# Optimization experiments

Hardware: AMD Instinct MI355X
Metric: run time of the kernel (lower is better)

## Reference

```python
"""Hybrid YOCO-style autoregressive decoder trunk (DEPTH layers, all mixers causal).

Layers 0 .. DEPTH//2-1 (mixer A): gated short convolution y = W_out(B * conv3(C * (W_in x))).
Layers DEPTH//2 .. DEPTH-1 (mixer B): native sparse attention with compressed-block,
selected-block (top-n, gathered) and sliding-window branches, merged by sigmoid gates.
All key/value-side quantities of mixer B (three K/V pairs, compressed block keys/values)
are computed ONCE from the residual stream after the last mixer-A layer and shared by
every mixer-B layer; each B layer owns its query / gate projection and output projection.
Every layer: half-step SwiGLU FFN, token mixer, half-step SwiGLU FFN (macaron); every
sub-layer is wrapped in sandwich RMSNorm and adaLN shift/scale/gate from c.
Positions: ALiBi linear penalties (no rotation) in all attention branches.

Inputs: x (BATCH, SEQ, D_MODEL), c (BATCH, D_MODEL), weights from setup_inputs().
Output: (BATCH, SEQ, D_MODEL).
"""
import jax
import jax.numpy as jnp
from jax import lax

D_MODEL = 1024
BATCH = 8
SEQ = 4096
DEPTH = 4

N_HEADS = 16
HEAD_DIM = D_MODEL // N_HEADS
N_KV_GROUPS = 4
HEADS_PER_GROUP = N_HEADS // N_KV_GROUPS
N_BRANCH = 3
CMP_LEN = 32
CMP_STRIDE = 16
CMP_HIDDEN = 4 * HEAD_DIM
SLC_LEN = 64
SLC_TOP_N = 16
WINDOW = 512
Q_BLOCK = 64
D_FF = 2816
CONV_WIDTH = 3
RMS_EPS = 1e-6
NEG_INF = -1e30
FORCE_SCORE = 1e30


def rms_norm(x, g):
    x32 = x.astype(jnp.float32)
    y = x32 * lax.rsqrt(jnp.mean(x32 * x32, axis=-1, keepdims=True) + RMS_EPS)
    return (y * g.astype(jnp.float32)).astype(x.dtype)


def masked_softmax(s, mask):
    s = jnp.where(mask, s, NEG_INF)
    m = jnp.max(s, axis=-1, keepdims=True)
    e = jnp.where(mask, jnp.exp(s - m), 0.0)
    return e / jnp.maximum(jnp.sum(e, axis=-1, keepdims=True), 1e-30)


def alibi_slopes():
    h = jnp.arange(1, N_HEADS + 1, dtype=jnp.float32)
    return jnp.exp2(-8.0 * h / N_HEADS).reshape(N_KV_GROUPS, HEADS_PER_GROUP)


def modulate_pre(x, g_pre, shift, scale):
    return rms_norm(x, g_pre) * (1.0 + scale[:, None, :]) + shift[:, None, :]


def gated_post_add(x, y, g_post, gate, weight):
    return x + weight * gate[:, None, :] * rms_norm(y, g_post)


def swiglu_ffn(h, w_in, w_out):
    g, u = jnp.split(h @ w_in, 2, axis=-1)
    return (jax.nn.silu(g) * u) @ w_out


def causal_shift(v, n):
    if n == 0:
        return v
    return jnp.pad(v[:, :-n], ((0, 0), (n, 0), (0, 0)))


def short_conv_mixer(h, w_in, conv_w, w_out):
    b_gate, c_gate, u = jnp.split(h @ w_in, 3, axis=-1)
    v = c_gate * u
    y = sum(conv_w[k] * causal_shift(v, CONV_WIDTH - 1 - k) for k in range(CONV_WIDTH))
    return (b_gate * y) @ w_out


def build_shared_kv(x, c, kv_norm_g, kv_ada_w, kv_ada_b, kv_w, cmp_pos, cmp_w1, cmp_w2):
    '''K/V side of every NSA branch, computed once from the residual stream x.'''
    B, S, _ = x.shape
    G, dh = N_KV_GROUPS, HEAD_DIM
    shift, scale = jnp.split(jax.nn.silu(c) @ kv_ada_w + kv_ada_b, 2, axis=-1)
    h = modulate_pre(x, kv_norm_g, shift, scale)
    kv = (h @ kv_w).reshape(B, S, N_BRANCH, 2, G, dh)
    kv = jnp.transpose(kv, (2, 3, 0, 4, 1, 5))
    n_cmp = (S - CMP_LEN) // CMP_STRIDE + 1
    tok = jnp.arange(n_cmp)[:, None] * CMP_STRIDE + jnp.arange(CMP_LEN)[None, :]
    blocks = kv[0][:, :, :, tok] + cmp_pos[:, None, None, None]
    blocks = blocks.reshape(2, B, G, n_cmp, CMP_LEN * dh)
    hid = jax.nn.gelu(jnp.einsum('kbgnf,kfh->kbgnh', blocks, cmp_w1))
    kv_cmp = jnp.einsum('kbgnh,khd->kbgnd', hid, cmp_w2)
    kv_slc = kv[1].reshape(2, B, G, S // SLC_LEN, SLC_LEN, dh)
    kv_win = jnp.pad(kv[2], ((0, 0), (0, 0), (0, 0), (WINDOW, 0), (0, 0)))
    return kv_cmp, kv_slc, kv_win


def nsa_mixer(h, kv_cmp, kv_slc, kv_win, w_in, w_out):
    B, S, _ = h.shape
    G, R, dh = N_KV_GROUPS, HEADS_PER_GROUP, HEAD_DIM
    f32 = jnp.float32
    proj = h @ w_in
    q = proj[..., :N_HEADS * dh].reshape(B, S, G, R, dh) * (dh ** -0.5)
    gates = jax.nn.sigmoid(proj[..., N_HEADS * dh:].astype(f32)).reshape(B, S, N_BRANCH, G, R)
    k_cmp, v_cmp = kv_cmp[0], kv_cmp[1]
    k_slc, v_slc = kv_slc[0], kv_slc[1]
    k_win, v_win = kv_win[0], kv_win[1]
    n_cmp = k_cmp.shape[2]
    n_slc = k_slc.shape[2]
    top_n = min(SLC_TOP_N, n_slc)
    cmp_start = jnp.arange(n_cmp) * CMP_STRIDE
    cmp_end = cmp_start + CMP_LEN - 1
    slc_start = jnp.arange(n_slc) * SLC_LEN
    overlap = ((cmp_start[:, None] < slc_start[None, :] + SLC_LEN)
               & (cmp_end[:, None] >= slc_start[None, :])).astype(f32)
    slopes = alibi_slopes()
    sl5 = slopes[None, :, :, None, None]
    bi = jnp.arange(B)[:, None, None, None]
    gi = jnp.arange(G)[None, :, None, None]
    blk = jnp.arange(n_slc)

    def attend_block(qi):
        q0 = qi * Q_BLOCK
        qb = lax.dynamic_slice_in_dim(q, q0, Q_BLOCK, axis=1)
        t = q0 + jnp.arange(Q_BLOCK)
        d_cmp = t[:, None] - cmp_end[None, :]
        s = jnp.einsum('bqgrd,bgnd->bgrqn', qb, k_cmp, preferred_element_type=f32)
        s = s - sl5 * d_cmp.astype(f32)
        p_cmp = masked_softmax(s, d_cmp >= 0)
        o_cmp = jnp.einsum('bgrqn,bgnd->bqgrd', p_cmp.astype(v_cmp.dtype), v_cmp)
        imp = jnp.einsum('bgrqn,nj->bgqj', p_cmp, overlap)
        cur = t // SLC_LEN
        forced = (blk[None, :] == 0) | (blk[None, :] == cur[:, None]) | (blk[None, :] == cur[:, None] - 1)
        future = slc_start[None, :] > t[:, None]
        imp = jnp.where(forced, FORCE_SCORE, jnp.where(future, NEG_INF, imp))
        _, idx = lax.top_k(imp, top_n)
        k_sel = k_slc[bi, gi, idx]
        v_sel = v_slc[bi, gi, idx]
        d_sel = t[None, None, :, None, None] - (idx[..., None] * SLC_LEN + jnp.arange(SLC_LEN))
        s = jnp.einsum('bqgrd,bgqnld->bgrqnl', qb, k_sel, preferred_element_type=f32)
        s = s - slopes[None, :, :, None, None, None] * d_sel[:, :, None].astype(f32)
        s = s.reshape(B, G, R, Q_BLOCK, top_n * SLC_LEN)
        m_sel = (d_sel >= 0)[:, :, None].reshape(B, G, 1, Q_BLOCK, top_n * SLC_LEN)
        p_sel = masked_softmax(s, m_sel).reshape(B, G, R, Q_BLOCK, top_n, SLC_LEN)
        o_sel = jnp.einsum('bgrqnl,bgqnld->bqgrd', p_sel.astype(v_sel.dtype), v_sel)
        kw = lax.dynamic_slice_in_dim(k_win, q0, WINDOW + Q_BLOCK, axis=2)
        vw = lax.dynamic_slice_in_dim(v_win, q0, WINDOW + Q_BLOCK, axis=2)
        spos = q0 - WINDOW + jnp.arange(WINDOW + Q_BLOCK)
        d_win = t[:, None] - spos[None, :]
        m_win = (d_win >= 0) & (d_win < WINDOW) & (spos[None, :] >= 0)
        s = jnp.einsum('bqgrd,bgkd->bgrqk', qb, kw, preferred_element_type=f32)
        s = s - sl5 * d_win.astype(f32)
        p_win = masked_softmax(s, m_win)
        o_win = jnp.einsum('bgrqk,bgkd->bqgrd', p_win.astype(vw.dtype), vw)
        g = lax.dynamic_slice_in_dim(gates, q0, Q_BLOCK, axis=1)
        o = (g[:, :, 0, :, :, None] * o_cmp.astype(f32)
             + g[:, :, 1, :, :, None] * o_sel.astype(f32)
             + g[:, :, 2, :, :, None] * o_win.astype(f32))
        return o.astype(h.dtype)

    o = lax.map(attend_block, jnp.arange(S // Q_BLOCK))
    o = jnp.moveaxis(o, 0, 1).reshape(B, S, N_HEADS * dh)
    return o @ w_out


def setup_inputs(seed: int = 0) -> dict:
    key = jax.random.key(seed)
    ks = jax.random.split(key, 20)
    f32 = jnp.float32
    D = D_MODEL
    n_a = DEPTH // 2
    n_b = DEPTH - n_a
    kv_cols = N_BRANCH * 2 * N_KV_GROUPS * HEAD_DIM

    def dense(k, shape, fan_in):
        return jax.random.normal(k, shape, f32) * fan_in ** -0.5

    def small(k, shape, s):
        return jax.random.normal(k, shape, f32) * s

    return {
        "x": jax.random.normal(ks[0], (BATCH, SEQ, D), f32),
        "c": jax.random.normal(ks[1], (BATCH, D), f32),
        "ada_w": dense(ks[2], (DEPTH, D, 9 * D), D),
        "ada_b": small(ks[3], (DEPTH, 9 * D), 0.01),
        "norm_g": 1.0 + small(ks[4], (DEPTH, 3, 2, D), 0.05),
        "ffn_w_in": dense(ks[5], (DEPTH, 2, D, 2 * D_FF), D),
        "ffn_w_out": dense(ks[6], (DEPTH, 2, D_FF, D), D_FF),
        "a_w_in": dense(ks[7], (n_a, D, 3 * D), D),
        "a_conv": dense(ks[8], (n_a, CONV_WIDTH, D), CONV_WIDTH),
        "a_w_out": dense(ks[9], (n_a, D, D), D),
        "kv_norm_g": 1.0 + small(ks[10], (D,), 0.05),
        "kv_ada_w": dense(ks[11], (D, 2 * D), D),
        "kv_ada_b": small(ks[12], (2 * D,), 0.01),
        "kv_w": dense(ks[13], (D, kv_cols), D),
        "cmp_pos": small(ks[14], (2, CMP_LEN, HEAD_DIM), 0.1),
        "cmp_w1": dense(ks[15], (2, CMP_LEN * HEAD_DIM, CMP_HIDDEN), CMP_LEN * HEAD_DIM),
        "cmp_w2": dense(ks[16], (2, CMP_HIDDEN, HEAD_DIM), CMP_HIDDEN),
        "b_w_in": dense(ks[17], (n_b, D, N_HEADS * HEAD_DIM + N_BRANCH * N_HEADS), D),
        "b_w_out": dense(ks[18], (n_b, N_HEADS * HEAD_DIM, D), N_HEADS * HEAD_DIM),
    }


def reference(x, c, ada_w, ada_b, norm_g, ffn_w_in, ffn_w_out, a_w_in, a_conv, a_w_out,
              kv_norm_g, kv_ada_w, kv_ada_b, kv_w, cmp_pos, cmp_w1, cmp_w2, b_w_in, b_w_out):
    B = x.shape[0]
    D = x.shape[-1]
    n_a = DEPTH // 2
    kv_cmp = kv_slc = kv_win = None
    for layer in range(DEPTH):
        if layer == n_a:
            kv_cmp, kv_slc, kv_win = build_shared_kv(
                x, c, kv_norm_g, kv_ada_w, kv_ada_b, kv_w, cmp_pos, cmp_w1, cmp_w2)
        mod = (jax.nn.silu(c) @ ada_w[layer] + ada_b[layer]).reshape(B, 3, 3, D)
        g = norm_g[layer]
        h = modulate_pre(x, g[0, 0], mod[:, 0, 0], mod[:, 0, 1])
        y = swiglu_ffn(h, ffn_w_in[layer, 0], ffn_w_out[layer, 0])
        x = gated_post_add(x, y, g[0, 1], mod[:, 0, 2], 0.5)
        h = modulate_pre(x, g[1, 0], mod[:, 1, 0], mod[:, 1, 1])
        if layer < n_a:
            y = short_conv_mixer(h, a_w_in[layer], a_conv[layer], a_w_out[layer])
        else:
            y = nsa_mixer(h, kv_cmp, kv_slc, kv_win, b_w_in[layer - n_a], b_w_out[layer - n_a])
        x = gated_post_add(x, y, g[1, 1], mod[:, 1, 2], 1.0)
        h = modulate_pre(x, g[2, 0], mod[:, 2, 0], mod[:, 2, 1])
        y = swiglu_ffn(h, ffn_w_in[layer, 1], ffn_w_out[layer, 1])
        x = gated_post_add(x, y, g[2, 1], mod[:, 2, 2], 0.5)
    return x
```

## Files before the change

kernel.hip:

```cpp
#include <hip/hip_runtime.h>
#include <hip/hip_cooperative_groups.h>
#include <cstdio>
#include <cstdint>
namespace cg = cooperative_groups;
namespace pg8 {
#define PG8_LAS __attribute__((address_space(3)))
typedef unsigned short bf16_t;
typedef short bf16x8 __attribute__((ext_vector_type(8)));
typedef float f32x4 __attribute__((ext_vector_type(4)));
typedef unsigned u32x4 __attribute__((ext_vector_type(4)));
constexpr int BM = 256, BK = 64, HALF = 128, HTB = HALF * BK * 2  , STAGE_BYTES = 8 * HTB, NXCD = 8, WGM = 8;

__host__ __device__ __forceinline__ int lds_byte(int r, int c) { const int st = (r >> 4) * 2 + (c >> 5), rr = r & 15, cc = c & 31, ob = rr * 64 + cc * 2; return st * 1024 + (ob ^ (((ob >> 9) & 1) << 5)); }
__host__ __device__ __forceinline__ void stage_rc(int b, int& R, int& C) { const int st = b / 1024, sb = b % 1024, swz = sb ^ (((sb >> 9) & 1) << 5); R = (st >> 1) * 16 + swz / 64; C = (st & 1) * 32 + (swz % 64) / 2; }
__host__ __device__ __forceinline__ int perm32(int rho) { const int n = rho >> 4, i = rho & 15; return 8 * (i >> 2) + 4 * n + (i & 3); }

struct Unit { int pm, pn; };
struct Gemm { const bf16_t* A; const bf16_t* Bt; int M, N, K, lda; };

struct StaticOrder {
    int nM, nN, nwg, G, c;
    __host__ __device__ void init(int M, int N, int G_, int c_) { nM = M / BM; nN = N / BM; nwg = nM * nN; G = G_; c = c_; }
    __host__ __device__ bool next(int i, Unit& u) const {
        const long L = (long)i * G + c; if (L >= nwg) return false;
// ... 90 lines not shown
            PG8_WAIT_V(8); PG8_WAIT_L(0); PG8_BAR; PG8_MMA(1, 0, At, B0); PG8_MMA(1, 1, At, B1); PG8_BAR; PG8_SCHED;
            } else {
            PG8_LDB(B0, 0, 0); PG8_SCHED; PG8_LDA(At, 0, 0); PG8_STAGE(PG8_SA(1, 1), a1 + hstepA, voffA);
            PG8_WAIT_L(8); PG8_BAR; PG8_WAIT_L(0); PG8_MMA(0, 0, At, B0); PG8_BAR; PG8_SCHED;
            PG8_LDB(B1, 0, 1); PG8_STAGE(PG8_SB(0, 0), b2, voffB);
            PG8_BAR; PG8_WAIT_L(0); PG8_MMA(0, 1, At, B1); PG8_BAR;
            PG8_LDA(At, 0, 1); PG8_STAGE(PG8_SA(0, 0), a2, voffA);
            PG8_BAR; PG8_WAIT_L(0); PG8_MMA(1, 0, At, B0); PG8_BAR; PG8_SCHED;
            PG8_STAGE(PG8_SB(0, 1), b2 + hstepB, voffB);
            PG8_WAIT_V(6); PG8_BAR; PG8_MMA(1, 1, At, B1); PG8_BAR;
            PG8_LDB(B0, 1, 0); PG8_SCHED; PG8_LDA(At, 1, 0); PG8_STAGE(PG8_SA(0, 1), a2 + hstepA, voffA);
            PG8_WAIT_L(8); PG8_BAR; PG8_WAIT_L(0); PG8_MMA(0, 0, At, B0); PG8_BAR; PG8_SCHED;
            PG8_LDB(B1, 1, 1); PG8_STAGE(PG8_SB(1, 0), b3, voffB);
            PG8_BAR; PG8_WAIT_L(0); PG8_MMA(0, 1, At, B1); PG8_BAR;
            PG8_LDA(At, 1, 1); PG8_STAGE(PG8_SA(1, 0), a3, voffA);
            PG8_BAR; PG8_WAIT_L(0); PG8_MMA(1, 0, At, B0); PG8_BAR; PG8_SCHED;
            PG8_STAGE(PG8_SB(1, 1), b3 + hstepB, voffB);
            PG8_WAIT_V(6); PG8_BAR; PG8_MMA(1, 1, At, B1); PG8_BAR;
            }
        }
        if constexpr (ALIGN_EPI) { if (wr == 0) PG8_BAR; }
        if constexpr (!Epi::AFTER_DRAIN) { E(acc, cur, wr, wc, fr, fq); S.done(cur); }
        if (!has_next) break;
#pragma unroll
        for (int a = 0; a < 2; ++a)
#pragma unroll
            for (int b = 0; b < 2; ++b)
#pragma unroll
                for (int m = 0; m < 4; ++m)
#pragma unroll
                    for (int n = 0; n < 2; ++n) acc[a][b][m][n] = (f32x4){0.f, 0.f, 0.f, 0.f};
        cur = nxt; cA = nA; cB = nB; ++ui;
        if constexpr (ALIGN_EPI) { if (wr == 1) PG8_BAR; }
    }
    PG8_WAIT_V(0);
    if constexpr (!ALIGN_EPI) { if (wr == 0) PG8_BAR; }
    PG8_BAR;
    if constexpr (Epi::AFTER_DRAIN) { E.fused(acc, cur, wr, wc, fr, fq, lds, wid, lane); S.done(cur); }
#undef PG8_SA
#undef PG8_SB
#undef PG8_STAGE
#undef PG8_LDA
#undef PG8_LDB
#undef PG8_MMA
#undef PG8_WAIT_V
#undef PG8_WAIT_L
#undef PG8_BAR
#undef PG8_SCHED
}
}
#define LAS __attribute__((address_space(3)))
using pg8::bf16_t; using pg8::bf16x8; using pg8::f32x4; using pg8::u32x4; using pg8::cvt_pk_bf16;
typedef float f32x16 __attribute__((ext_vector_type(16)));
typedef unsigned u32x2 __attribute__((ext_vector_type(2)));
typedef float f32x2 __attribute__((ext_vector_type(2)));

constexpr int T = 32768, D = 1024, FF = 2816, SEQ = 4096, NBATCH = 8;
constexpr int NPH = 45;
constexpr float EPS = 1e-6f, LOG2E = 1.4426950408889634f;
constexpr size_t MiB = 1u << 20;
constexpr size_t WS_FIN = 0;
constexpr size_t WS_FOUT = WS_FIN + 88 * MiB;
constexpr size_t WS_AIN = WS_FOUT + 44 * MiB;
constexpr size_t WS_AOUT = WS_AIN + 12 * MiB;
constexpr size_t WS_KVW = WS_AOUT + 4 * MiB;
constexpr size_t WS_CW1 = WS_KVW + 3 * MiB;
constexpr size_t WS_BIN = WS_CW1 + 2 * MiB;
constexpr size_t WS_BOUT = WS_BIN + 5 * MiB;
constexpr size_t WS_MOD = WS_BOUT + 4 * MiB;
constexpr size_t WS_KVMOD = WS_MOD + 4ull * 8 * 9216 * 4;
constexpr size_t WS_CBIAS = WS_KVMOD + 8ull * 2048 * 4;
constexpr size_t WS_H = WS_MOD + 2 * MiB;
constexpr size_t WS_HID = WS_H + 64 * MiB;
constexpr size_t WS_Y = WS_HID + 176 * MiB;
constexpr size_t WS_PART = WS_Y + 64 * MiB;
constexpr size_t WS_GATES = WS_PART + 2 * MiB;
constexpr size_t WS_KC = WS_GATES + 6 * MiB;
constexpr size_t WS_KS = WS_KC + 33 * MiB;
constexpr size_t WS_KW = WS_KS + 16 * MiB;
constexpr size_t WS_VST = WS_KW + 16 * MiB;
constexpr size_t WS_VWT = WS_VST + 16 * MiB;
constexpr size_t WS_HIDC = WS_VWT + 16 * MiB;
constexpr size_t WS_KCMP = WS_HIDC + 8 * MiB;
constexpr size_t WS_VCMPT = WS_KCMP + 1 * MiB;
constexpr size_t WS_BAR = WS_VCMPT + 1 * MiB;
constexpr size_t WS_END = WS_BAR + 1 * MiB;
constexpr int LDS_BYTES = 135168;

struct Params { const float* in[19]; float* out; unsigned char* ws; int ph_lo, ph_hi; };
enum { I_X = 0, I_C, I_ADAW, I_ADAB, I_NORMG, I_FIN, I_FOUT, I_AIN, I_ACONV, I_AOUT, I_KVNG, I_KVADAW, I_KVADAB, I_KVW, I_CPOS, I_CW1, I_CW2, I_BIN, I_BOUT };

__device__ __forceinline__ float bf2f(unsigned short b) { return __uint_as_float((unsigned)b << 16); }
__device__ __forceinline__ float fexp2(float x) { return __builtin_amdgcn_exp2f(x); }
__device__ __forceinline__ float frcp(float x) { return __builtin_amdgcn_rcpf(x); }
__device__ __forceinline__ float silu_f(float g) { return g * frcp(1.f + fexp2(-g * LOG2E)); }
__device__ __forceinline__ float wave_sum(float v) {
#pragma unroll
    for (int o = 1; o < 64; o <<= 1) v += __shfl_xor(v, o);
    return v;
}
template <class Tp> __device__ __forceinline__ Tp* uptr(Tp* p) { const unsigned long long v = (unsigned long long)p; const unsigned lo = __builtin_amdgcn_readfirstlane((unsigned)v), hi = __builtin_amdgcn_readfirstlane((unsigned)(v >> 32)); typedef __attribute__((address_space(1))) Tp* gptr_t; gptr_t gp = (gptr_t)(((unsigned long long)hi << 32) | lo); return (Tp*)gp; }
#define LDS_WAIT() asm volatile("s_waitcnt lgkmcnt(0)" ::: "memory")

namespace pg8 {
__device__ __forceinline__ u32x4 pack8(const f32x4 a, const f32x4 b) { u32x4 w; w.x = cvt_pk_bf16(a[0], a[1]); w.y = cvt_pk_bf16(a[2], a[3]); w.z = cvt_pk_bf16(b[0], b[1]); w.w = cvt_pk_bf16(b[2], b[3]); return w; }
struct EpiSwiglu {
// ... 66 lines not shown
            const int col0 = u.pn * BM + wc * 32 + 8 * fq; const float sc = 0.125f * LOG2E;
#pragma unroll
            for (int ai = 0; ai < 2; ++ai)
#pragma unroll
                for (int m = 0; m < 4; ++m)
#pragma unroll
                    for (int bj = 0; bj < 2; ++bj)
                        *(u32x4*)(Q + (size_t)(row0 + ai * HALF + m * 16) * D + col0 + bj * HALF) = pack8(acc[ai][bj][m][0] * sc, acc[ai][bj][m][1] * sc);
        } else {
            const int col0 = wc * 32 + 8 * fq;
            if (col0 < 48) {
#pragma unroll
                for (int ai = 0; ai < 2; ++ai)
#pragma unroll
                    for (int m = 0; m < 4; ++m) {
                        float* gp = G + (size_t)(row0 + ai * HALF + m * 16) * 48 + col0;
#pragma unroll
                        for (int n = 0; n < 2; ++n) { f32x4 s;
#pragma unroll
                            for (int e = 0; e < 4; ++e) s[e] = frcp(1.f + fexp2(-acc[ai][0][m][n][e] * LOG2E));
                            *(f32x4*)(gp + 4 * n) = s; }
                    }
            }
        }
    }
};
struct EpiKV {
    static constexpr bool PERM = true, AFTER_DRAIN = false;
    bf16_t *KC, *KS, *KW, *VSt, *VWt;
    __device__ __forceinline__ void operator()(const f32x4 (&acc)[2][2][4][2], const Unit& u, int wr, int wc, int fr, int fq) const {
        const int br = u.pn >> 1, kv = u.pn & 1;
        const int row0 = u.pm * BM + wr * 64 + fr, b = row0 >> 12;
        const int d0 = (wc & 1) * 32 + 8 * fq;
        if (br == 0 || kv == 0) {
            bf16_t* base = br == 0 ? KC + (size_t)kv * 32 * 4096 * 64 : (br == 1 ? KS : KW);
#pragma unroll
            for (int ai = 0; ai < 2; ++ai)
#pragma unroll
                for (int m = 0; m < 4; ++m)
#pragma unroll
                    for (int bj = 0; bj < 2; ++bj) {
                        const int s = (row0 + ai * HALF + m * 16) & 4095, g = 2 * bj + (wc >> 1);
                        *(u32x4*)(base + ((size_t)(b * 4 + g) * 4096 + s) * 64 + d0) = pack8(acc[ai][bj][m][0], acc[ai][bj][m][1]);
                    }
        } else {
            bf16_t* base = br == 1 ? VSt : VWt;
#pragma unroll
            for (int ai = 0; ai < 2; ++ai)
#pragma unroll
                for (int m = 0; m < 4; ++m)
#pragma unroll
                    for (int bj = 0; bj < 2; ++bj) {
                        const int s = (row0 + ai * HALF + m * 16) & 4095, g = 2 * bj + (wc >> 1);
                        bf16_t* p = base + ((size_t)(b * 4 + g) * 64 + d0) * 4096 + s;
                        const u32x4 w = pack8(acc[ai][bj][m][0], acc[ai][bj][m][1]);
                        p[0 * 4096] = (bf16_t)(w.x & 0xffffu); p[1 * 4096] = (bf16_t)(w.x >> 16); p[2 * 4096] = (bf16_t)(w.y & 0xffffu); p[3 * 4096] = (bf16_t)(w.y >> 16);
                        p[4 * 4096] = (bf16_t)(w.z & 0xffffu); p[5 * 4096] = (bf16_t)(w.z >> 16); p[6 * 4096] = (bf16_t)(w.w & 0xffffu); p[7 * 4096] = (bf16_t)(w.w >> 16);
                    }
        }
    }
};
struct EpiCmp1 {
    static constexpr bool PERM = true, AFTER_DRAIN = false;
    bf16_t* O; const float* cbias;
    __device__ __forceinline__ void operator()(const f32x4 (&acc)[2][2][4][2], const Unit& u, int wr, int wc, int fr, int fq) const {
        const int row0 = u.pm * BM + wr * 64 + fr, col0 = wc * 32 + 8 * fq;
#pragma unroll
        for (int bj = 0; bj < 2; ++bj) {
            const f32x4 b0 = *(const f32x4*)(cbias + u.pn * 256 + col0 + bj * HALF), b1 = *(const f32x4*)(cbias + u.pn * 256 + col0 + bj * HALF + 4);
#pragma unroll
            for (int ai = 0; ai < 2; ++ai)
#pragma unroll
                for (int m = 0; m < 4; ++m) {
                    f32x4 x0 = acc[ai][bj][m][0] + b0, x1 = acc[ai][bj][m][1] + b1;
#pragma unroll
                    for (int e = 0; e < 4; ++e) {
                        { const float x = x0[e], z = 1.5957691216f * (x + 0.044715f * x * x * x); x0[e] = x * frcp(1.f + fexp2(-z * LOG2E)); }
                        { const float x = x1[e], z = 1.5957691216f * (x + 0.044715f * x * x * x); x1[e] = x * frcp(1.f + fexp2(-z * LOG2E)); }
                    }
                    *(u32x4*)(O + (size_t)(row0 + ai * HALF + m * 16) * 256 + col0 + bj * HALF) = pack8(x0, x1);
                }
        }
    }
};
struct DiagOrder {
    int G, c;
    __device__ bool next(int i, Unit& u) const { const int L = i * G + c; if (L >= 64) return false; u.pm = L; u.pn = L >> 5; return true; }
    __device__ __forceinline__ void a_ready(const Unit&) const {}
    __device__ __forceinline__ void done(const Unit&) const {}
};
}
struct Ctx { LAS unsigned char* lds; int tid, lane, wave, G, bid; };

__device__ __forceinline__ void conv_item(const float* W, int ldw, int ncv, int src_col0, int K, bf16_t* WT, int dst_row0, int kb, LAS float* scr, int lane) {
    const int k0 = 64 * kb, col = src_col0 + (lane & 31); const bool ok = col < ncv;
#pragma unroll 8
    for (int i = 0; i < 32; ++i) { const int kk = 2 * i + (lane >> 5); scr[kk * 33 + (lane & 31)] = ok ? W[(size_t)(k0 + kk) * ldw + col] : 0.f; }
    LDS_WAIT(); asm volatile("" ::: "memory");
    const int c = lane & 7;
#pragma unroll
    for (int j = 0; j < 4; ++j) { const int n = (lane >> 3) + 8 * j; const LAS float* s = scr + (8 * c) * 33 + n;
        u32x4 o; o.x = cvt_pk_bf16(s[0 * 33], s[1 * 33]); o.y = cvt_pk_bf16(s[2 * 33], s[3 * 33]); o.z = cvt_pk_bf16(s[4 * 33], s[5 * 33]); o.w = cvt_pk_bf16(s[6 * 33], s[7 * 33]);
        *(u32x4*)(WT + (size_t)(dst_row0 + n) * K + k0 + 8 * c) = o; }
    LDS_WAIT(); asm volatile("" ::: "memory");
}
#define PIN(k) uptr(LP->in[k])
__device__ __forceinline__ void p0_phase(const Ctx& X, const LAS Params* LP) {
    unsigned char* ws = uptr(LP->ws);
    LAS float* sc = (LAS float*)X.lds;
    LAS float* red = (LAS float*)(X.lds + 32768);
// ... 85 lines not shown
                for (int j = 0; j < 4; ++j) *(f32x4*)(A.xout + (size_t)row * D + c0 + 256 * j) = xv[q][j];
            }
            if (A.h) {
                float s = 0.f;
#pragma unroll
                for (int j = 0; j < 4; ++j) s += (xv[q][j][0] * xv[q][j][0] + xv[q][j][1] * xv[q][j][1]) + (xv[q][j][2] * xv[q][j][2] + xv[q][j][3] * xv[q][j][3]);
                const float r = __builtin_amdgcn_rsqf(wave_sum(s) * (1.f / D) + EPS);
#pragma unroll
                for (int j = 0; j < 4; ++j) { const int c = c0 + 256 * j;
                    const f32x4 g = *(const f32x4*)(A.gpre + c), sh = *(const f32x4*)(A.shift + (size_t)b * A.bstride + c), scl = *(const f32x4*)(A.scale + (size_t)b * A.bstride + c);
                    const f32x4 hv = xv[q][j] * r * g * (scl + 1.f) + sh; u32x2 o; o.x = cvt_pk_bf16(hv[0], hv[1]); o.y = cvt_pk_bf16(hv[2], hv[3]);
                    *(u32x2*)(A.h + (size_t)row * D + c) = o; }
                if (A.h2) {
#pragma unroll
                    for (int j = 0; j < 4; ++j) { const int c = c0 + 256 * j;
                        const f32x4 g = *(const f32x4*)(A.gpre2 + c), sh = *(const f32x4*)(A.shift2 + (size_t)b * 2048 + c), scl = *(const f32x4*)(A.scale2 + (size_t)b * 2048 + c);
                        const f32x4 hv = xv[q][j] * r * g * (scl + 1.f) + sh; u32x2 o; o.x = cvt_pk_bf16(hv[0], hv[1]); o.y = cvt_pk_bf16(hv[2], hv[3]);
                        *(u32x2*)(A.h2 + (size_t)row * D + c) = o; }
                }
            }
        } }
    }
}

__device__ __forceinline__ void unpack8(const u32x4 w, float (&f)[8]) {
    f[0] = __uint_as_float(w.x << 16); f[1] = __uint_as_float(w.x & 0xffff0000u); f[2] = __uint_as_float(w.y << 16); f[3] = __uint_as_float(w.y & 0xffff0000u);
    f[4] = __uint_as_float(w.z << 16); f[5] = __uint_as_float(w.z & 0xffff0000u); f[6] = __uint_as_float(w.w << 16); f[7] = __uint_as_float(w.w & 0xffff0000u);
}
__device__ __forceinline__ void conv_phase(const Ctx& X, const bf16_t* V, const bf16_t* Bg, const float* cw, bf16_t* Z) {
    const int gt = X.bid * 512 + X.tid, NT = X.G * 512;
    for (int i = gt; i < T * 128; i += NT) {
        const int row = i >> 7, c = (i & 127) * 8, s = row & 4095;
        const u32x4 z0 = {0u, 0u, 0u, 0u};
        const u32x4 v2 = *(const u32x4*)(V + (size_t)row * D + c), v1 = s >= 1 ? *(const u32x4*)(V + (size_t)(row - 1) * D + c) : z0, v0 = s >= 2 ? *(const u32x4*)(V + (size_t)(row - 2) * D + c) : z0;
        const u32x4 bb = *(const u32x4*)(Bg + (size_t)row * D + c);
        float a0[8], a1[8], a2[8], bf[8], o[8]; unpack8(v0, a0); unpack8(v1, a1); unpack8(v2, a2); unpack8(bb, bf);
#pragma unroll
        for (int e = 0; e < 8; ++e) o[e] = bf[e] * (cw[c + e] * a0[e] + cw[D + c + e] * a1[e] + cw[2 * D + c + e] * a2[e]);
        u32x4 w; w.x = cvt_pk_bf16(o[0], o[1]); w.y = cvt_pk_bf16(o[2], o[3]); w.z = cvt_pk_bf16(o[4], o[5]); w.w = cvt_pk_bf16(o[6], o[7]);
        *(u32x4*)(Z + (size_t)row * D + c) = w;
    }
}

__device__ __forceinline__ void cmp2_phase(const Ctx& X, const bf16_t* hidc, const float* w2, bf16_t* kcmp, bf16_t* vcmpT) {
    const int gt = X.bid * 512 + X.tid, NT = X.G * 512;
    for (int i = gt; i < 16384 * 16; i += NT) {
        const int row = i >> 4, c = (i & 15) * 4, kv = row >> 13, rr = row & 8191;
        const float* w = w2 + (size_t)kv * 256 * 64 + c; const bf16_t* hp = hidc + (size_t)row * 256;
        f32x4 a = {0.f, 0.f, 0.f, 0.f};
        for (int k = 0; k < 256; k += 8) { float hf[8]; unpack8(*(const u32x4*)(hp + k), hf);
#pragma unroll
            for (int e = 0; e < 8; ++e) a += *(const f32x4*)(w + (size_t)(k + e) * 64) * hf[e]; }
        if (kv == 0) { u32x2 o; o.x = cvt_pk_bf16(a[0], a[1]); o.y = cvt_pk_bf16(a[2], a[3]); *(u32x2*)(kcmp + (size_t)rr * 64 + c) = o; }
        else { const int bg = rr >> 8, n = rr & 255; bf16_t* p = vcmpT + ((size_t)bg * 64 + c) * 256 + n; const unsigned w0 = cvt_pk_bf16(a[0], a[1]), w1 = cvt_pk_bf16(a[2], a[3]);
            p[0] = (bf16_t)(w0 & 0xffffu); p[256] = (bf16_t)(w0 >> 16); p[512] = (bf16_t)(w1 & 0xffffu); p[768] = (bf16_t)(w1 >> 16); }
    }
}
struct AttnArgs { const bf16_t* Q; const float* gates; const bf16_t *kcmp, *vcmpT, *KS, *VSt, *KW, *VWt; bf16_t* O; };

__device__ __forceinline__ void load_k(bf16x8 (&kf)[4], const bf16_t* Kb, int key0, int jr, int h) {
    const bf16x8* p = (const bf16x8*)(Kb + (size_t)(key0 + jr) * 64 + h * 8);
#pragma unroll
    for (int ks = 0; ks < 4; ++ks) kf[ks] = p[2 * ks];
}
__device__ __forceinline__ void load_v(bf16x8 (&vf)[4], const bf16_t* Vt, int ldv, int key0, int j, int h) {
#pragma unroll
    for (int s = 0; s < 2; ++s)
#pragma unroll
        for (int dt = 0; dt < 2; ++dt) vf[s * 2 + dt] = *(const bf16x8*)(Vt + (size_t)(dt * 32 + j) * ldv + key0 + 16 * s + 8 * h);
}
__device__ __forceinline__ f32x16 qk_mma(const bf16x8 (&kf)[4], const bf16x8 (&qf)[4], const f32x16& bc) {
    f32x16 acc = __builtin_amdgcn_mfma_f32_32x32x16_bf16(kf[0], qf[0], bc, 0, 0, 0);
#pragma unroll
    for (int ks = 1; ks < 4; ++ks) acc = __builtin_amdgcn_mfma_f32_32x32x16_bf16(kf[ks], qf[ks], acc, 0, 0, 0);
    return acc;
}
__device__ __forceinline__ void pv_mma(f32x16 (&o)[2], const bf16x8 (&vf)[4], const f32x16& p) {
#pragma unroll
    for (int s = 0; s < 2; ++s) {
        u32x4 w; w.x = cvt_pk_bf16(p[8 * s + 0], p[8 * s + 1]); w.y = cvt_pk_bf16(p[8 * s + 2], p[8 * s + 3]); w.z = cvt_pk_bf16(p[8 * s + 4], p[8 * s + 5]); w.w = cvt_pk_bf16(p[8 * s + 6], p[8 * s + 7]);
        const bf16x8 pb = __builtin_bit_cast(bf16x8, w);
#pragma unroll
        for (int dt = 0; dt < 2; ++dt) o[dt] = __builtin_amdgcn_mfma_f32_32x32x16_bf16(vf[s * 2 + dt], pb, o[dt], 0, 0, 0);
    }
}
__device__ __forceinline__ void pf_block(const bf16_t* Kb, const bf16_t* Vt, int ldv, int key0, int lane, LAS unsigned* junk) {
    __builtin_amdgcn_global_load_lds((const unsigned*)(Kb + (size_t)(key0 + lane) * 64), junk, 4, 0, 0);
    __builtin_amdgcn_global_load_lds((const unsigned*)(Vt + (size_t)lane * ldv + key0), junk, 4, 0, 0);
}
__device__ __forceinline__ unsigned run_mask(int kstart, int lo, int hi) {
    const int a = max(lo - kstart, 0), b = min(hi - kstart, 7);
    return a <= b ? ((1u << (b + 1)) - 1u) & ~((1u << a) - 1u) : 0u;
}
__device__ __forceinline__ float max16(const f32x16& s) {
    float a = fmaxf(fmaxf(s[0], s[1]), s[2]), b = fmaxf(fmaxf(s[3], s[4]), s[5]), c = fmaxf(fmaxf(s[6], s[7]), s[8]), d = fmaxf(fmaxf(s[9], s[10]), s[11]), e = fmaxf(fmaxf(s[12], s[13]), s[14]);
    return fmaxf(fmaxf(fmaxf(a, b), fmaxf(c, d)), fmaxf(e, s[15]));
}
__device__ __forceinline__ void softmax_step(f32x16& s, bool full, unsigned vm, float off, float& m, float& l, f32x16 (&o)[2], bool lane_on = true) {
    if (!full) {
#pragma unroll
        for (int v = 0; v < 16; ++v) s[v] = ((vm >> v) & 1u) ? s[v] : -1e30f;
    }
    float tm = max16(s);
    if (full && !lane_on) tm = -1e30f;
    tm = fmaxf(tm, __shfl_xor(tm, 32)) + off;
    const float mn = fmaxf(m, tm);
    if (__any(mn > m)) { const float al = fexp2(m - mn); l *= al; o[0] = o[0] * al; o[1] = o[1] * al; }
    m = mn; const float ml = (full && !lane_on) ? 3e38f : mn - off;
    float ps = 0.f;
    if (full) {
#pragma unroll
        for (int v = 0; v < 16; ++v) { const float p = fexp2(s[v] - ml); s[v] = p; ps += p; }
    } else {
#pragma unroll
        for (int v = 0; v < 16; ++v) { const float p = ((vm >> v) & 1u) ? fexp2(s[v] - ml) : 0.f; s[v] = p; ps += p; }
    }
    l += ps;
}

__device__ __forceinline__ void glds16(const void* gsrc, unsigned lds_dst) { unsigned keep;
    asm volatile("s_mov_b32 %0, m0\n\ts_mov_b32 m0, %2\n\ts_nop 0\n\tglobal_load_lds_dwordx4 %1, off\n\ts_mov_b32 m0, %0" : "=&s"(keep) : "v"(gsrc), "s"(lds_dst) : "memory"); }
struct AttnSrc { const bf16_t *Kc, *Vc, *Kw, *Vw, *Ks, *Vs; };
__device__ __forceinline__ void ring_load(const AttnSrc& S, int type, int key0, unsigned slot_addr, int wave, int lane) {
    const int q = lane & 7;
#pragma unroll
    for (int e = 0; e < 2; ++e) {
        const int pr = (2 * wave + e) & 7, i = 8 * pr + (lane >> 3), c = q ^ ((i >> 1) & 7);
        const bf16_t* src;
        if (wave < 4) { const bf16_t* kb = type == 0 ? S.Kc : (type == 1 ? S.Kw : S.Ks); const int il = i & 31, kp = (il & ~12) | ((il & 4) << 1) | ((il & 8) >> 1);
                        src = kb + (size_t)(key0 + (i & 32) + kp) * 64 + 8 * c; }
        else { const bf16_t* vb = type == 0 ? S.Vc : (type == 1 ? S.Vw : S.Vs); const int ldv = type == 0 ? 256 : 4096; src = vb + (size_t)i * ldv + key0 + 8 * c; }
        glds16(src, slot_addr + (wave < 4 ? 0u : 8192u) + (unsigned)pr * 1024u);
    }
}
#define RING_WAIT_BAR() do { asm volatile("s_waitcnt vmcnt(4)" ::: "memory"); __builtin_amdgcn_s_barrier(); asm volatile("" ::: "memory"); } while (0)
#define RING_DRAIN_BAR() do { asm volatile("s_waitcnt vmcnt(0) lgkmcnt(0)" ::: "memory"); __builtin_amdgcn_s_barrier(); asm volatile("" ::: "memory"); } while (0)
__device__ __forceinline__ void ring_read_k(bf16x8 (&kf)[4], const LAS unsigned char* slot, int hf, int rowoff, int sw, int h) {
#pragma unroll
    for (int ks = 0; ks < 4; ++ks) kf[ks] = *(const LAS bf16x8*)(slot + hf * 4096 + rowoff + (((2 * ks + h) * 16) ^ sw));
}
__device__ __forceinline__ void ring_read_v(bf16x8 (&vf)[4], const LAS unsigned char* slot, int hf, int rowoff, int sw, int h) {
#pragma unroll
    for (int s = 0; s < 2; ++s)
#pragma unroll
        for (int dt = 0; dt < 2; ++dt) vf[s * 2 + dt] = *(const LAS bf16x8*)(slot + 8192 + dt * 4096 + rowoff + (((4 * hf + 2 * s + h) * 16) ^ sw));
}

__device__ __forceinline__ void attn_item(const Ctx& X, const AttnArgs& A, int b, int g, int qt, const int mode = 3) {
    int lane_ = X.lane; asm volatile("" : "+v"(lane_));
    const int lane = lane_, h = lane >> 5, j = lane & 31, ql = j >> 2, r = j & 3, wave = X.wave;
    const int tb = qt * 64, t0 = tb + wave * 8, t = t0 + ql, head = g * 4 + r, bg = b * 4 + g, cur = qt;
    const size_t row = (size_t)b * SEQ + t;
    const int rowoff = j * 128, sw = ((j >> 1) & 7) * 16;
    RING_DRAIN_BAR();
    bf16x8 qf[4];
#pragma unroll
    for (int ks = 0; ks < 4; ++ks) qf[ks] = *(const bf16x8*)(A.Q + row * D + head * 64 + ks * 16 + h * 8);
    const float sl2 = fexp2(-0.5f * (float)(head + 1)) * LOG2E;
    const float g0 = A.gates[row * 48 + head], g1 = A.gates[row * 48 + 16 + head], g2 = A.gates[row * 48 + 32 + head];
    asm volatile("" :: "v"(qf[0]), "v"(qf[1]), "v"(qf[2]), "v"(qf[3]), "v"(g0), "v"(g1), "v"(g2));
    f32x16 o[2], bc;
#pragma unroll
    for (int v = 0; v < 16; ++v) { o[0][v] = 0.f; o[1][v] = 0.f; }
    LAS float* cm = (LAS float*)(X.lds + wave * 8192);
    LAS float* ob = cm + lane;
    const LAS unsigned char* ring = X.lds + 65536;
    const unsigned ring_a = (unsigned)(unsigned long long)ring;
    LAS unsigned long long* ux = (LAS unsigned long long*)(X.lds + 131072);
    AttnSrc S; S.Kc = A.kcmp + (size_t)bg * 256 * 64; S.Vc = A.vcmpT + (size_t)bg * 64 * 256; S.Kw = A.KW + (size_t)bg * 4096 * 64; S.Vw = A.VWt + (size_t)bg * 64 * 4096;
    S.Ks = A.KS + (size_t)bg * 4096 * 64; S.Vs = A.VSt + (size_t)bg * 64 * 4096;
    float m, l;
    bf16x8 kc[4], vf[4];

    const int ntb = (((tb + 63 - 31) >> 4) >> 5) + 1, nb1 = (ntb + 1) >> 1;
    const int nmax_w = (t0 + 7 - 31) >> 4, nmax_t = (t - 31) >> 4, nmin_w = (t0 - 31) >> 4;
    const int ntile = nmax_w >= 0 ? (nmax_w >> 5) + 1 : 0;
#pragma unroll
    for (int v = 0; v < 16; ++v) bc[v] = 16.f * sl2 * (float)(8 * h + 16 * (v >> 3) + (v & 7)) + sl2 * (float)(31 - ql);
    m = -1e30f; l = 0.f;
    {
        const int n1 = 2 * nb1;
#define CMP_BLK(i) ((i) < nb1 ? nb1 - 1 - (i) : 2 * nb1 - 1 - min((i), n1 - 1))
        for (int i = 0; i < 3; ++i) ring_load(S, 0, CMP_BLK(i) * 64, ring_a + (unsigned)(i & 3) * 16384u, wave, lane);
        float inv = 0.f;
#pragma unroll 1
        for (int i = 0; i < n1; ++i) {
            RING_WAIT_BAR();
            ring_load(S, 0, CMP_BLK(i + 3) * 64, ring_a + (unsigned)((i + 3) & 3) * 16384u, wave, lane);
            const int blk = CMP_BLK(i); const LAS unsigned char* slot = ring + (i & 3) * 16384;
            if (i == nb1) { l += __shfl_xor(l, 32); inv = 1.f / fmaxf(l, 1e-30f); }
#pragma unroll 1
            for (int hf = 1; hf >= 0; --hf) {
                const int tile = 2 * blk + hf;
                if (tile < ntile) {
                    ring_read_k(kc, slot, hf, rowoff, sw, h);
                    const unsigned vm = run_mask(tile * 32 + 8 * h, 0, nmax_t) | (run_mask(tile * 32 + 16 + 8 * h, 0, nmax_t) << 8);
                    const float off = sl2 * (float)(512 * tile - t0);
                    if (i < nb1) {
                        f32x16 s = qk_mma(kc, qf, bc);
                        softmax_step(s, tile * 32 + 31 <= nmin_w, vm, off, m, l, o);
                    } else {
                        ring_read_v(vf, slot, hf, rowoff, sw, h);
                        f32x16 s = qk_mma(kc, qf, bc);
                        const float ml = m - off;
#pragma unroll
                        for (int v = 0; v < 16; ++v) {
                            const float p = ((vm >> v) & 1u) ? fexp2(s[v] - ml) * inv : 0.f; s[v] = p;
                            float x = p; x += __shfl_xor(x, 1); x += __shfl_xor(x, 2);
                            if ((v & 3) == r) cm[ql * 256 + tile * 32 + 16 * (v >> 3) + 8 * h + (v & 7)] = x;
                        }
                        pv_mma(o, vf, s);
                    }
                }
            }
        }
#undef CMP_BLK
    }
    RING_DRAIN_BAR();
    const int wb1b = qt, wb0b = max(tb - 511, 0) >> 6, nWb = wb1b - wb0b + 1;
    const int kt0 = max(t0 - 511, 0) >> 5, kt1 = (t0 + 7) >> 5;
    int li = 0;
    for (; li < 3 && li < nWb; ++li) ring_load(S, 1, (wb1b - li) * 64, ring_a + (unsigned)(li & 3) * 16384u, wave, lane);
    unsigned long long mq = 0ull, uni = 0ull, alln = ~0ull;
    {
        const unsigned long long causal = cur >= 63 ? ~0ull : ((1ull << (cur + 1)) - 1ull);
        if (cur + 1 <= 16) { mq = causal; uni = causal; alln = causal; }
        else {
#pragma unroll 1
            for (int q = 0; q < 8; ++q) {
                float iv;
                if (lane == 0 || lane == cur || lane == cur - 1) iv = 1e30f;
                else if (lane > cur) iv = -1.f;
                else { const LAS float* c = cm + q * 256 + 4 * lane; iv = (((c[-1] + c[0]) + c[1]) + c[2]) + c[3]; }
                const int ib = __float_as_int(iv);
                int Tb = 0; unsigned long long ge = causal;
#pragma unroll 1
                for (int bit = 30; bit >= 0; --bit) {
                    const int cand = Tb | (1 << bit); const unsigned long long bm = __ballot(ib >= cand); const int c = __popcll(bm);
                    if (c >= 16) { Tb = cand; ge = bm; if (c == 16) break; }
                }
                unsigned long long mk = ge;
                if (__popcll(ge) > 16) {
                    const unsigned long long gt = __ballot(ib > Tb); unsigned long long eq = ge & ~gt; int need = 16 - __popcll(gt); mk = gt;
                    for (; need > 0; --need) { const unsigned long long low = eq & (0ull - eq); mk |= low; eq ^= low; }
                }
                mk &= causal;
                uni |= mk; alln &= mk; if (ql == q) mq = mk;
            }
        }
    }
    if (lane == 0) ux[wave] = uni;
    asm volatile("s_waitcnt lgkmcnt(0)" ::: "memory"); __builtin_amdgcn_s_barrier(); asm volatile("" ::: "memory");
    unsigned long long bun = 0ull;
#pragma unroll
    for (int w = 0; w < 8; ++w) bun |= ux[w];
    { const unsigned lo = __builtin_amdgcn_readfirstlane((unsigned)bun), hi = __builtin_amdgcn_readfirstlane((unsigned)(bun >> 32)); bun = ((unsigned long long)hi << 32) | lo; }
    const int n2 = nWb + __popcll(bun);
    unsigned long long lmask = bun; int ljb = 0;
#define LOAD_STEP2() do { int ty_, k0_; \
        if (li < nWb) { ty_ = 1; k0_ = (wb1b - li) * 64; } \
        else { ty_ = 2; if (li < n2) { ljb = 63 - __builtin_clzll(lmask); lmask &= ~(1ull << ljb); } k0_ = ljb * 64; } \
        ring_load(S, ty_, k0_, ring_a + (unsigned)(li & 3) * 16384u, wave, lane); ++li; } while (0)
    while (li < 3) LOAD_STEP2();
#pragma unroll
    for (int v = 0; v < 16; ++v) { ob[v * 64] = g0 * o[0][v]; ob[(16 + v) * 64] = g0 * o[1][v]; o[0][v] = 0.f; o[1][v] = 0.f; }
#pragma unroll
    for (int v = 0; v < 16; ++v) bc[v] = sl2 * (float)(8 * h + 16 * (v >> 3) + (v & 7) - ql);
    m = -1e30f; l = 0.f;
    int ci = 0;
#pragma unroll 1
    for (; ci < nWb; ++ci) {
        RING_WAIT_BAR();
        LOAD_STEP2();
        const int wb = wb1b - ci; const LAS unsigned char* slot = ring + (ci & 3) * 16384;
#pragma unroll 1
        for (int hf = 1; hf >= 0; --hf) {
            const int kt = 2 * wb + hf, key0 = kt * 32;
            if (kt >= kt0 && kt <= kt1 && (mode & 2)) {
                ring_read_k(kc, slot, hf, rowoff, sw, h); ring_read_v(vf, slot, hf, rowoff, sw, h);
                f32x16 s = qk_mma(kc, qf, bc);
                const bool full = (key0 + 31 <= t0) && (key0 >= t0 + 7 - 511);
                const unsigned vm = run_mask(key0 + 8 * h, t - 511, t) | (run_mask(key0 + 16 + 8 * h, t - 511, t) << 8);
                softmax_step(s, full, vm, sl2 * (float)(key0 - t0), m, l, o);
                pv_mma(o, vf, s);
            }
        }
    }
    {
        l += __shfl_xor(l, 32);
        const float sc = g2 / fmaxf(l, 1e-30f);
#pragma unroll
        for (int v = 0; v < 16; ++v) { ob[v * 64] += sc * o[0][v]; ob[(16 + v) * 64] += sc * o[1][v]; o[0][v] = 0.f; o[1][v] = 0.f; }
    }
    m = -1e30f; l = 0.f;
    {
        unsigned long long cmask = bun;
#pragma unroll 1
        for (; ci < n2; ++ci) {
// ... 279 lines not shown
```

Before: 7.920 ms.

## Block-tile transposed V layouts, preload all compressed tiles, rank-based top-n selection

Stores the transposed selected/window V and compressed V in 64-key blocks so each ring load reads a contiguous 8 KB tile instead of rows strided by the full sequence. The compressed branch now loads all its blocks into LDS up front and runs two plain passes over the tiles, with DPP quad reductions replacing shuffles. Top-16 block selection switches from a bitwise ballot search to an LDS rank count, with low mantissa bits replaced by the lane index to break ties. This cuts strided global traffic and serial ballot loops, but assumes nb1 fits in four ring slots and slightly truncates score precision in the ranking.

```diff
diff --git a/kernel.hip b/kernel.hip
--- a/kernel.hip
+++ b/kernel.hip
@@ -166,6 +166,7 @@
 #define LAS __attribute__((address_space(3)))
 using pg8::bf16_t; using pg8::bf16x8; using pg8::f32x4; using pg8::u32x4; using pg8::cvt_pk_bf16;
 typedef float f32x16 __attribute__((ext_vector_type(16)));
+typedef int i32x4 __attribute__((ext_vector_type(4)));
 typedef unsigned u32x2 __attribute__((ext_vector_type(2)));
 typedef float f32x2 __attribute__((ext_vector_type(2)));
 
@@ -338,10 +339,10 @@
 #pragma unroll
                     for (int bj = 0; bj < 2; ++bj) {
                         const int s = (row0 + ai * HALF + m * 16) & 4095, g = 2 * bj + (wc >> 1);
-                        bf16_t* p = base + ((size_t)(b * 4 + g) * 64 + d0) * 4096 + s;
+                        bf16_t* p = base + (((size_t)(b * 4 + g) * 64 + (s >> 6)) * 64 + d0) * 64 + (s & 63);
                         const u32x4 w = pack8(acc[ai][bj][m][0], acc[ai][bj][m][1]);
-                        p[0 * 4096] = (bf16_t)(w.x & 0xffffu); p[1 * 4096] = (bf16_t)(w.x >> 16); p[2 * 4096] = (bf16_t)(w.y & 0xffffu); p[3 * 4096] = (bf16_t)(w.y >> 16);
-                        p[4 * 4096] = (bf16_t)(w.z & 0xffffu); p[5 * 4096] = (bf16_t)(w.z >> 16); p[6 * 4096] = (bf16_t)(w.w & 0xffffu); p[7 * 4096] = (bf16_t)(w.w >> 16);
+                        p[0 * 64] = (bf16_t)(w.x & 0xffffu); p[1 * 64] = (bf16_t)(w.x >> 16); p[2 * 64] = (bf16_t)(w.y & 0xffffu); p[3 * 64] = (bf16_t)(w.y >> 16);
+                        p[4 * 64] = (bf16_t)(w.z & 0xffffu); p[5 * 64] = (bf16_t)(w.z >> 16); p[6 * 64] = (bf16_t)(w.w & 0xffffu); p[7 * 64] = (bf16_t)(w.w >> 16);
                     }
         }
     }
@@ -533,8 +534,8 @@
 #pragma unroll
             for (int e = 0; e < 8; ++e) a += *(const f32x4*)(w + (size_t)(k + e) * 64) * hf[e]; }
         if (kv == 0) { u32x2 o; o.x = cvt_pk_bf16(a[0], a[1]); o.y = cvt_pk_bf16(a[2], a[3]); *(u32x2*)(kcmp + (size_t)rr * 64 + c) = o; }
-        else { const int bg = rr >> 8, n = rr & 255; bf16_t* p = vcmpT + ((size_t)bg * 64 + c) * 256 + n; const unsigned w0 = cvt_pk_bf16(a[0], a[1]), w1 = cvt_pk_bf16(a[2], a[3]);
-            p[0] = (bf16_t)(w0 & 0xffffu); p[256] = (bf16_t)(w0 >> 16); p[512] = (bf16_t)(w1 & 0xffffu); p[768] = (bf16_t)(w1 >> 16); }
+        else { const int bg = rr >> 8, n = rr & 255; bf16_t* p = vcmpT + (((size_t)bg * 4 + (n >> 6)) * 64 + c) * 64 + (n & 63); const unsigned w0 = cvt_pk_bf16(a[0], a[1]), w1 = cvt_pk_bf16(a[2], a[3]);
+            p[0] = (bf16_t)(w0 & 0xffffu); p[64] = (bf16_t)(w0 >> 16); p[128] = (bf16_t)(w1 & 0xffffu); p[192] = (bf16_t)(w1 >> 16); }
     }
 }
 struct AttnArgs { const bf16_t* Q; const float* gates; const bf16_t *kcmp, *vcmpT, *KS, *VSt, *KW, *VWt; bf16_t* O; };
@@ -610,7 +611,7 @@
         const bf16_t* src;
         if (wave < 4) { const bf16_t* kb = type == 0 ? S.Kc : (type == 1 ? S.Kw : S.Ks); const int il = i & 31, kp = (il & ~12) | ((il & 4) << 1) | ((il & 8) >> 1);
                         src = kb + (size_t)(key0 + (i & 32) + kp) * 64 + 8 * c; }
-        else { const bf16_t* vb = type == 0 ? S.Vc : (type == 1 ? S.Vw : S.Vs); const int ldv = type == 0 ? 256 : 4096; src = vb + (size_t)i * ldv + key0 + 8 * c; }
+        else { const bf16_t* vb = type == 0 ? S.Vc : (type == 1 ? S.Vw : S.Vs); src = vb + ((size_t)(key0 >> 6) * 64 + i) * 64 + 8 * c; }
         glds16(src, slot_addr + (wave < 4 ? 0u : 8192u) + (unsigned)pr * 1024u);
     }
 }
@@ -639,7 +640,6 @@
     for (int ks = 0; ks < 4; ++ks) qf[ks] = *(const bf16x8*)(A.Q + row * D + head * 64 + ks * 16 + h * 8);
     const float sl2 = fexp2(-0.5f * (float)(head + 1)) * LOG2E;
     const float g0 = A.gates[row * 48 + head], g1 = A.gates[row * 48 + 16 + head], g2 = A.gates[row * 48 + 32 + head];
-    asm volatile("" :: "v"(qf[0]), "v"(qf[1]), "v"(qf[2]), "v"(qf[3]), "v"(g0), "v"(g1), "v"(g2));
     f32x16 o[2], bc;
 #pragma unroll
     for (int v = 0; v < 16; ++v) { o[0][v] = 0.f; o[1][v] = 0.f; }
@@ -648,6 +648,7 @@
     const LAS unsigned char* ring = X.lds + 65536;
     const unsigned ring_a = (unsigned)(unsigned long long)ring;
     LAS unsigned long long* ux = (LAS unsigned long long*)(X.lds + 131072);
+    LAS int* tk = (LAS int*)(X.lds + 131072 + 64 + wave * 256);
     AttnSrc S; S.Kc = A.kcmp + (size_t)bg * 256 * 64; S.Vc = A.vcmpT + (size_t)bg * 64 * 256; S.Kw = A.KW + (size_t)bg * 4096 * 64; S.Vw = A.VWt + (size_t)bg * 64 * 4096;
     S.Ks = A.KS + (size_t)bg * 4096 * 64; S.Vs = A.VSt + (size_t)bg * 64 * 4096;
     float m, l;
@@ -660,42 +661,34 @@
     for (int v = 0; v < 16; ++v) bc[v] = 16.f * sl2 * (float)(8 * h + 16 * (v >> 3) + (v & 7)) + sl2 * (float)(31 - ql);
     m = -1e30f; l = 0.f;
     {
-        const int n1 = 2 * nb1;
-#define CMP_BLK(i) ((i) < nb1 ? nb1 - 1 - (i) : 2 * nb1 - 1 - min((i), n1 - 1))
-        for (int i = 0; i < 3; ++i) ring_load(S, 0, CMP_BLK(i) * 64, ring_a + (unsigned)(i & 3) * 16384u, wave, lane);
-        float inv = 0.f;
+        for (int i = 0; i < nb1; ++i) ring_load(S, 0, i * 64, ring_a + (unsigned)i * 16384u, wave, lane);
+        asm volatile("" :: "v"(qf[0]), "v"(qf[1]), "v"(qf[2]), "v"(qf[3]), "v"(g0), "v"(g1), "v"(g2));
+        RING_DRAIN_BAR();
 #pragma unroll 1
-        for (int i = 0; i < n1; ++i) {
-            RING_WAIT_BAR();
-            ring_load(S, 0, CMP_BLK(i + 3) * 64, ring_a + (unsigned)((i + 3) & 3) * 16384u, wave, lane);
-            const int blk = CMP_BLK(i); const LAS unsigned char* slot = ring + (i & 3) * 16384;
-            if (i == nb1) { l += __shfl_xor(l, 32); inv = 1.f / fmaxf(l, 1e-30f); }
+        for (int tile = ntile - 1; tile >= 0; --tile) {
+            const LAS unsigned char* slot = ring + (tile >> 1) * 16384; const int hf = tile & 1;
+            ring_read_k(kc, slot, hf, rowoff, sw, h);
+            const unsigned vm = run_mask(tile * 32 + 8 * h, 0, nmax_t) | (run_mask(tile * 32 + 16 + 8 * h, 0, nmax_t) << 8);
+            f32x16 s = qk_mma(kc, qf, bc);
+            softmax_step(s, tile * 32 + 31 <= nmin_w, vm, sl2 * (float)(512 * tile - t0), m, l, o);
+        }
+        l += __shfl_xor(l, 32);
+        const float inv = 1.f / fmaxf(l, 1e-30f);
 #pragma unroll 1
-            for (int hf = 1; hf >= 0; --hf) {
-                const int tile = 2 * blk + hf;
-                if (tile < ntile) {
-                    ring_read_k(kc, slot, hf, rowoff, sw, h);
-                    const unsigned vm = run_mask(tile * 32 + 8 * h, 0, nmax_t) | (run_mask(tile * 32 + 16 + 8 * h, 0, nmax_t) << 8);
-                    const float off = sl2 * (float)(512 * tile - t0);
-                    if (i < nb1) {
-                        f32x16 s = qk_mma(kc, qf, bc);
-                        softmax_step(s, tile * 32 + 31 <= nmin_w, vm, off, m, l, o);
-                    } else {
-                        ring_read_v(vf, slot, hf, rowoff, sw, h);
-                        f32x16 s = qk_mma(kc, qf, bc);
-                        const float ml = m - off;
-#pragma unroll
-                        for (int v = 0; v < 16; ++v) {
-                            const float p = ((vm >> v) & 1u) ? fexp2(s[v] - ml) * inv : 0.f; s[v] = p;
-                            float x = p; x += __shfl_xor(x, 1); x += __shfl_xor(x, 2);
-                            if ((v & 3) == r) cm[ql * 256 + tile * 32 + 16 * (v >> 3) + 8 * h + (v & 7)] = x;
-                        }
-                        pv_mma(o, vf, s);
-                    }
-                }
-            }
-        }
-#undef CMP_BLK
+        for (int tile = ntile - 1; tile >= 0; --tile) {
+            const LAS unsigned char* slot = ring + (tile >> 1) * 16384; const int hf = tile & 1;
+            ring_read_k(kc, slot, hf, rowoff, sw, h); ring_read_v(vf, slot, hf, rowoff, sw, h);
+            const unsigned vm = run_mask(tile * 32 + 8 * h, 0, nmax_t) | (run_mask(tile * 32 + 16 + 8 * h, 0, nmax_t) << 8);
+            f32x16 s = qk_mma(kc, qf, bc);
+            const float ml = m - sl2 * (float)(512 * tile - t0);
+#pragma unroll
+            for (int v = 0; v < 16; ++v) {
+                const float p = ((vm >> v) & 1u) ? fexp2(s[v] - ml) * inv : 0.f; s[v] = p;
+                float x = p; x += __int_as_float(__builtin_amdgcn_mov_dpp(__float_as_int(x), 0xB1, 0xf, 0xf, true)); x += __int_as_float(__builtin_amdgcn_mov_dpp(__float_as_int(x), 0x4E, 0xf, 0xf, true));
+                if ((v & 3) == r) cm[ql * 256 + tile * 32 + 16 * (v >> 3) + 8 * h + (v & 7)] = x;
+            }
+            pv_mma(o, vf, s);
+        }
     }
     RING_DRAIN_BAR();
     const int wb1b = qt, wb0b = max(tb - 511, 0) >> 6, nWb = wb1b - wb0b + 1;
@@ -713,18 +706,13 @@
                 if (lane == 0 || lane == cur || lane == cur - 1) iv = 1e30f;
                 else if (lane > cur) iv = -1.f;
                 else { const LAS float* c = cm + q * 256 + 4 * lane; iv = (((c[-1] + c[0]) + c[1]) + c[2]) + c[3]; }
-                const int ib = __float_as_int(iv);
-                int Tb = 0; unsigned long long ge = causal;
-#pragma unroll 1
-                for (int bit = 30; bit >= 0; --bit) {
-                    const int cand = Tb | (1 << bit); const unsigned long long bm = __ballot(ib >= cand); const int c = __popcll(bm);
-                    if (c >= 16) { Tb = cand; ge = bm; if (c == 16) break; }
-                }
-                unsigned long long mk = ge;
-                if (__popcll(ge) > 16) {
-                    const unsigned long long gt = __ballot(ib > Tb); unsigned long long eq = ge & ~gt; int need = 16 - __popcll(gt); mk = gt;
-                    for (; need > 0; --need) { const unsigned long long low = eq & (0ull - eq); mk |= low; eq ^= low; }
-                }
+                const int key = (__float_as_int(iv) & ~63) | (63 - lane);
+                tk[lane] = key;
+                int rank = 0;
+#pragma unroll
+                for (int i4 = 0; i4 < 16; ++i4) { const i32x4 kv = *(const LAS i32x4*)(tk + 4 * i4);
+                    rank += (kv[0] > key ? 1 : 0) + (kv[1] > key ? 1 : 0) + (kv[2] > key ? 1 : 0) + (kv[3] > key ? 1 : 0); }
+                unsigned long long mk = __ballot(rank < 16);
                 mk &= causal;
                 uni |= mk; alln &= mk; if (ql == q) mq = mk;
             }
```

Measured after the change: 7.790 ms. Within noise of the previous version (-1.6%).
